# Kernel optimization log

Measured on AMD Instinct MI355X. Metric: run time of the kernel, lower is better.

Reference implementation:

```python
import jax, jax.numpy as jnp
from jax import lax
import numpy as np

D_MODEL = 1024
BATCH = 32
SEQ = 256
DEPTH = 4
DEC_BATCH = 4
DEC_SEQ = 2048
PAST_LEN = 512

GRID_W = 64
HEAD_DIM = 64
N_MOD = 6
EPS = 1e-6
ROPE_BASE = 10000.0
NEG = -1e30
MLA_HEADS = 12
Q_LORA = 384
KV_LORA = 256
QK_NOPE = 64
QK_ROPE = 32
V_DIM = 64
MLA_SCALE = (QK_NOPE + QK_ROPE) ** -0.5
MLA_QBLOCK = 128
POOL_WINDOWS = (2, 4, 8, 16)
POOL_GROUP = D_MODEL // 16
POOL_DIM = 4 * POOL_GROUP
NA_HEADS = 8
NA_KH_MAX = 8
NA_KW = 16
NA_QCB = 16
NA_KCB = 32
SWA_HEADS = 8
SWA_KV_HEADS = 2
SWA_GROUP = SWA_HEADS // SWA_KV_HEADS
SWA_WINDOW = 128
SWA_BLOCK = 128
D_FF = 2816
CONV_W = 3
EVEN_IN = Q_LORA + KV_LORA + QK_ROPE + POOL_DIM
ODD_IN = 3 * NA_HEADS * HEAD_DIM + (SWA_HEADS + 2 * SWA_KV_HEADS) * HEAD_DIM
MIX_WIDTH = MLA_HEADS * V_DIM + POOL_DIM
N_EVEN = (DEPTH + 1) // 2
N_ODD = DEPTH // 2


def rmsnorm(x, g):
    xf = x.astype(jnp.float32)
    y = xf * lax.rsqrt(jnp.mean(xf * xf, axis=-1, keepdims=True) + EPS)
    return (y * g.astype(jnp.float32)).astype(x.dtype)


def adaln(cvec, w_mod, b_mod):
    m = jax.nn.silu(cvec) @ w_mod + b_mod
    return m.reshape(cvec.shape[0], N_MOD, D_MODEL)[:, :, None, :]


def modulate(h, shift, scale):
    return h * (1 + scale) + shift


def rope_2d(x):
    n, r = x.shape[1], x.shape[-1]
    half = r // 2
    nf = half // 2
    t = jnp.arange(n)
    freqs = ROPE_BASE ** (-jnp.arange(nf, dtype=jnp.float32) / nf)

    def rot(xp, pos):
        ang = pos.astype(jnp.float32)[:, None] * freqs
        cos, sin = jnp.cos(ang)[:, None, :], jnp.sin(ang)[:, None, :]
        x1, x2 = xp[..., :nf], xp[..., nf:]
        return jnp.concatenate([x1 * cos - x2 * sin, x1 * sin + x2 * cos], axis=-1)

    out = jnp.concatenate([rot(x[..., :half], t // GRID_W), rot(x[..., half:], t % GRID_W)], axis=-1)
    return out.astype(x.dtype)


def attend(q, k, v, sink=None):
    d = q.shape[-1]
    s = jnp.einsum('bqhgd,bkhd->bhgqk', q, k).astype(jnp.float32) * (d ** -0.5)
    if sink is not None:
        sk = sink.reshape(1, SWA_KV_HEADS, SWA_GROUP, 1, 1).astype(jnp.float32)
        s = jnp.concatenate([s, jnp.broadcast_to(sk, s.shape[:-1] + (1,))], axis=-1)
    p = jax.nn.softmax(s, axis=-1)
    if sink is not None:
        p = p[..., :-1]
    return jnp.einsum('bhgqk,bkhd->bqhgd', p.astype(v.dtype), v)


def multiscale_pool(xp, w_pool, pool_scale):
    b, n, _ = xp.shape
    xf = xp.astype(jnp.float32)
    cs = jnp.concatenate([jnp.zeros_like(xf[:, :1]), jnp.cumsum(xf, axis=1)], axis=1)
    t = np.arange(n)
    outs = []
    for g, w in enumerate(POOL_WINDOWS):
        lo = np.clip(t - w // 2, 0, n)
        hi = np.clip(t + w // 2, 0, n)
        sl = slice(g * POOL_GROUP, (g + 1) * POOL_GROUP)
        seg = cs[:, :, sl]
        cnt = jnp.asarray((hi - lo).astype(np.float32))[None, :, None]
        outs.append((seg[:, hi] - seg[:, lo]) / cnt - xf[:, :, sl])
    p = jnp.stack(outs, axis=2)
    y = jnp.einsum('bngc,gcd->bngd', p, w_pool.astype(jnp.float32)).reshape(b, n, POOL_DIM)
    return (y * pool_scale.astype(jnp.float32)).astype(xp.dtype)


def mla_split(z):
    a = Q_LORA
    b_ = a + KV_LORA
    c_ = b_ + QK_ROPE
    return z[..., :a], z[..., a:b_], z[..., b_:c_], z[..., c_:]


def mla_queries(qa, g_q, w_uq, positional):
    b, n, _ = qa.shape
    q = (rmsnorm(qa, g_q) @ w_uq).reshape(b, n, MLA_HEADS, QK_NOPE + QK_ROPE)
    q_nope, q_rope = q[..., :QK_NOPE], q[..., QK_NOPE:]
    if positional:
        q_rope = rope_2d(q_rope)
    return q_nope, q_rope


def mla_expand(latent, w_ukv):
    b, n, _ = latent.shape
    kv = (latent[..., :KV_LORA] @ w_ukv).reshape(b, n, MLA_HEADS, QK_NOPE + V_DIM)
    return kv[..., :QK_NOPE], latent[..., KV_LORA:], kv[..., QK_NOPE:]


def mla_attend(q_nope, q_rope, k_nope, k_rope, v):
    s = (jnp.einsum('bqhd,bkhd->bhqk', q_nope, k_nope)
         + jnp.einsum('bqhr,bkr->bhqk', q_rope, k_rope)).astype(jnp.float32) * MLA_SCALE
    p = jax.nn.softmax(s, axis=-1).astype(v.dtype)
    return jnp.einsum('bhqk,bkhd->bqhd', p, v)


def even_context(h, w_in, g_q, g_kv, w_uq, w_ukv, w_pool, pool_scale, w_out):
    b, n, _ = h.shape
    qa, ckv, kr, xp = mla_split(h @ w_in)
    latent = jnp.concatenate([rmsnorm(ckv, g_kv), kr], axis=-1)
    q_nope, q_rope = mla_queries(qa, g_q, w_uq, False)
    k_nope, k_rope, v = mla_expand(latent, w_ukv)
    o = mla_attend(q_nope, q_rope, k_nope, k_rope, v).reshape(b, n, MLA_HEADS * V_DIM)
    y_pool = multiscale_pool(xp, w_pool, pool_scale)
    return jnp.concatenate([o, y_pool], axis=-1) @ w_out, latent


def even_latent(h, lat_ctx, w_in, g_q, g_kv, w_uq, w_ukv, w_pool, pool_scale, w_out):
    b, n, _ = h.shape
    qa, ckv, kr, xp = mla_split(h @ w_in)
    kr = rope_2d(kr[:, :, None, :])[:, :, 0, :]
    lat = jnp.concatenate([rmsnorm(ckv, g_kv), kr], axis=-1)
    q_nope, q_rope = mla_queries(qa, g_q, w_uq, True)
    k_nope, k_rope, v = mla_expand(jnp.concatenate([lat, lat_ctx.astype(lat.dtype)], axis=1), w_ukv)
    nb = n // MLA_QBLOCK
    qn_b = q_nope.reshape(b, nb, MLA_QBLOCK, MLA_HEADS, QK_NOPE).swapaxes(0, 1)
    qr_b = q_rope.reshape(b, nb, MLA_QBLOCK, MLA_HEADS, QK_ROPE).swapaxes(0, 1)
    o = lax.map(lambda qs: mla_attend(qs[0], qs[1], k_nope, k_rope, v), (qn_b, qr_b))
    o = o.swapaxes(0, 1).reshape(b, n, MLA_HEADS * V_DIM)
    y_pool = multiscale_pool(xp, w_pool, pool_scale)
    return jnp.concatenate([o, y_pool], axis=-1) @ w_out


def odd_split(z):
    b, n, _ = z.shape
    dna = NA_HEADS * HEAD_DIM
    dsq = SWA_HEADS * HEAD_DIM
    dkv = SWA_KV_HEADS * HEAD_DIM
    offs = [int(o) for o in np.cumsum([0, dna, dna, dna, dsq, dkv, dkv])]
    parts = [z[..., offs[i]:offs[i + 1]] for i in range(6)]
    q_na = parts[0].reshape(b, n, NA_HEADS, HEAD_DIM)
    k_na = parts[1].reshape(b, n, NA_HEADS, HEAD_DIM)
    v_na = parts[2].reshape(b, n, NA_HEADS, HEAD_DIM)
    q_sw = parts[3].reshape(b, n, SWA_KV_HEADS, SWA_GROUP, HEAD_DIM)
    k_sw = parts[4].reshape(b, n, SWA_KV_HEADS, HEAD_DIM)
    v_sw = parts[5].reshape(b, n, SWA_KV_HEADS, HEAD_DIM)
    return q_na, k_na, v_na, q_sw, k_sw, v_sw


def na_latent(q, k, v, k_ctx, v_ctx, rpb):
    b, n, hh, d = q.shape
    rows = n // GRID_W
    kh = min(NA_KH_MAX, rows)
    ncb = GRID_W // NA_QCB
    row_start = np.clip(np.arange(rows) - kh // 2, 0, rows - kh)
    dr_idx = row_start[:, None] + np.arange(kh)[None, :] - np.arange(rows)[:, None] + NA_KH_MAX - 1
    qcol = np.arange(GRID_W).reshape(ncb, NA_QCB)
    kcol_start = np.clip(np.arange(ncb) * NA_QCB - (NA_KCB - NA_QCB) // 2, 0, GRID_W - NA_KCB)
    kcol = kcol_start[:, None] + np.arange(NA_KCB)[None, :]
    qcol_start = np.clip(qcol - NA_KW // 2, 0, GRID_W - NA_KW)
    col_mask = (kcol[:, None, :] >= qcol_start[..., None]) & (kcol[:, None, :] < qcol_start[..., None] + NA_KW)
    dc_idx = np.clip(kcol[:, None, :] - qcol[..., None] + NA_KW - 1, 0, 2 * NA_KW - 2)
    kg = k.reshape(b, rows, GRID_W, hh, d)
    vg = v.reshape(b, rows, GRID_W, hh, d)
    qg = q.reshape(b, rows, ncb, NA_QCB, hh, d).swapaxes(0, 1)
    scale = d ** -0.5
    nloc = kh * NA_KCB
    mask = jnp.asarray(col_mask)[:, :, None, :]

    def row_block(args):
        q_r, r0, dr = args
        k_r = lax.dynamic_slice_in_dim(kg, r0, kh, axis=1)[:, :, kcol]
        v_r = lax.dynamic_slice_in_dim(vg, r0, kh, axis=1)[:, :, kcol]
        s_loc = jnp.einsum('bcqhd,bkcjhd->bhcqkj', q_r, k_r).astype(jnp.float32) * scale
        bias = rpb[:, dr[None, None, :, None], dc_idx[:, :, None, :]].astype(jnp.float32)
        s_loc = jnp.where(mask, s_loc + bias, NEG)
        s_ctx = jnp.einsum('bcqhd,blhd->bhcql', q_r, k_ctx).astype(jnp.float32) * scale
        s = jnp.concatenate([s_loc.reshape(b, hh, ncb, NA_QCB, nloc), s_ctx], axis=-1)
        p = jax.nn.softmax(s, axis=-1).astype(v.dtype)
        p_loc = p[..., :nloc].reshape(b, hh, ncb, NA_QCB, kh, NA_KCB)
        return (jnp.einsum('bhcqkj,bkcjhd->bcqhd', p_loc, v_r)
                + jnp.einsum('bhcql,blhd->bcqhd', p[..., nloc:], v_ctx))

    o = lax.map(row_block, (qg, jnp.asarray(row_start, jnp.int32), jnp.asarray(dr_idx, jnp.int32)))
    return o.swapaxes(0, 1).reshape(b, n, hh * d)


def swa_latent(q, k, v, k_ctx, v_ctx, sink):
    b, n, hk, g, d = q.shape
    nb = n // SWA_BLOCK
    span = SWA_BLOCK + 2 * SWA_WINDOW
    scale = d ** -0.5
    qb = q.reshape(b, nb, SWA_BLOCK, hk, g, d)
    padw = ((0, 0), (SWA_WINDOW, SWA_WINDOW), (0, 0), (0, 0))
    idx = np.arange(nb)[:, None] * SWA_BLOCK + np.arange(span)[None, :]
    kb = jnp.pad(k, padw)[:, idx]
    vb = jnp.pad(v, padw)[:, idx]
    tq = np.arange(nb)[:, None, None] * SWA_BLOCK + np.arange(SWA_BLOCK)[None, :, None]
    sk = np.arange(nb)[:, None, None] * SWA_BLOCK - SWA_WINDOW + np.arange(span)[None, None, :]
    band = (sk >= 0) & (sk < n) & (np.abs(tq - sk) <= SWA_WINDOW)
    s_loc = jnp.einsum('bnqhgd,bnkhd->bnhgqk', qb, kb).astype(jnp.float32) * scale
    s_loc = jnp.where(jnp.asarray(band)[None, :, None, None], s_loc, NEG)
    s_ctx = jnp.einsum('bnqhgd,blhd->bnhgql', qb, k_ctx).astype(jnp.float32) * scale
    s_sink = jnp.broadcast_to(sink.reshape(1, 1, hk, g, 1, 1).astype(jnp.float32), s_loc.shape[:-1] + (1,))
    s = jnp.concatenate([s_loc, s_ctx, s_sink], axis=-1)
    p = jax.nn.softmax(s, axis=-1).astype(v.dtype)
    o = (jnp.einsum('bnhgqk,bnkhd->bnqhgd', p[..., :span], vb)
         + jnp.einsum('bnhgql,blhd->bnqhgd', p[..., span:-1], v_ctx))
    return o.reshape(b, n, hk * g * d)


def odd_context(h, w_in, sink, w_out):
    b, n, _ = h.shape
    q_na, k_na, v_na, q_sw, k_sw, v_sw = odd_split(h @ w_in)
# ... rest of the reference not shown
```

## Files before the change

kernel.hip:

```cpp
#include <hip/hip_runtime.h>
#include <hip/hip_cooperative_groups.h>
#include <cstdio>
#include <cstdint>
namespace cg = cooperative_groups;
namespace pg8 {
#define PG8_LAS __attribute__((address_space(3)))
typedef unsigned short bf16_t;
typedef short bf16x8 __attribute__((ext_vector_type(8)));
typedef float f32x4 __attribute__((ext_vector_type(4)));
typedef unsigned u32x4 __attribute__((ext_vector_type(4)));
constexpr int BM = 256, BK = 64, HALF = 128, HTB = HALF * BK * 2  , STAGE_BYTES = 8 * HTB, NXCD = 8, WGM = 8;

__host__ __device__ __forceinline__ int lds_byte(int r, int c) { const int st = (r >> 4) * 2 + (c >> 5), rr = r & 15, cc = c & 31, ob = rr * 64 + cc * 2; return st * 1024 + (ob ^ (((ob >> 9) & 1) << 5)); }
__host__ __device__ __forceinline__ void stage_rc(int b, int& R, int& C) { const int st = b / 1024, sb = b % 1024, swz = sb ^ (((sb >> 9) & 1) << 5); R = (st >> 1) * 16 + swz / 64; C = (st & 1) * 32 + (swz % 64) / 2; }
__host__ __device__ __forceinline__ int perm32(int rho) { const int n = rho >> 4, i = rho & 15; return 8 * (i >> 2) + 4 * n + (i & 3); }

struct Unit { int pm, pn; };
struct Gemm { const bf16_t* A; const bf16_t* Bt; int M, N, K; };

struct StaticOrder {
    int nM, nN, nwg, G, c;
    __host__ __device__ void init(int M, int N, int G_, int c_) { nM = M / BM; nN = N / BM; nwg = nM * nN; G = G_; c = c_; }
    __host__ __device__ bool next(int i, Unit& u) const {
        const long L = (long)i * G + c; if (L >= nwg) return false;
// ... 208 lines not shown
#endif
struct Args { const float* in[28]; float* out; unsigned char* ws; };

__device__ __forceinline__ unsigned pk2(float lo, float hi) { f32x2_t v = {lo, hi}; bf16x2_t b = __builtin_convertvector(v, bf16x2_t); return __builtin_bit_cast(unsigned, b); }
__device__ __forceinline__ float bflo(unsigned u) { return __uint_as_float(u << 16); }
__device__ __forceinline__ float bfhi(unsigned u) { return __uint_as_float(u & 0xffff0000u); }
__device__ __forceinline__ void unpack8(const u32x4 w, float* f) { f[0] = bflo(w.x); f[1] = bfhi(w.x); f[2] = bflo(w.y); f[3] = bfhi(w.y); f[4] = bflo(w.z); f[5] = bfhi(w.z); f[6] = bflo(w.w); f[7] = bfhi(w.w); }
__device__ __forceinline__ u32x4 pack8(const float* f) { u32x4 w; w.x = pk2(f[0], f[1]); w.y = pk2(f[2], f[3]); w.z = pk2(f[4], f[5]); w.w = pk2(f[6], f[7]); return w; }
__device__ __forceinline__ float wave_sum(float v) {
#pragma unroll
    for (int o = 1; o < 64; o <<= 1) v += __shfl_xor(v, o);
    return v;
}
#define LDS_WAIT() asm volatile("s_waitcnt lgkmcnt(0)" ::: "memory")
__device__ __forceinline__ int vec_of_row(int m) { return m < NPR ? 0 : 1 + ((m - NPR) >> 11); }

__device__ __forceinline__ void tr_item(const float* __restrict__ W, int ldw, bf16* __restrict__ WT, int ldt, float* scr, int lane) {
    {
        f32x4 t[8];
#pragma unroll
        for (int i = 0; i < 8; ++i) t[i] = *(const f32x4*)(W + (size_t)(8 * i + (lane >> 3)) * ldw + 4 * (lane & 7));
#pragma unroll
        for (int i = 0; i < 8; ++i) { float* d = scr + (8 * i + (lane >> 3)) * 33 + 4 * (lane & 7); d[0] = t[i].x; d[1] = t[i].y; d[2] = t[i].z; d[3] = t[i].w; }
    }
    LDS_WAIT();
    const int c = lane & 7;
#pragma unroll
    for (int j = 0; j < 4; ++j) { const int n = (lane >> 3) + 8 * j; const float* s = scr + (8 * c) * 33 + n;
        u32x4 o; o.x = pk2(s[0 * 33], s[1 * 33]); o.y = pk2(s[2 * 33], s[3 * 33]); o.z = pk2(s[4 * 33], s[5 * 33]); o.w = pk2(s[6 * 33], s[7 * 33]);
        *(u32x4*)(WT + (size_t)n * ldt + 8 * c) = o; }
    LDS_WAIT();
}
__device__ __forceinline__ void tr_job(int r, const float* src, int ldw, int nblk, int col0, bf16* dst, int ldt, int row0, float* scr, int lane) {
    const int kb = r / nblk, nb = r % nblk;
    tr_item(src + (size_t)(64 * kb) * ldw + col0 + 32 * nb, ldw, dst + (size_t)(row0 + 32 * nb) * ldt + 64 * kb, ldt, scr, lane);
}

struct EpiRes {
    static constexpr bool PERM = false, AFTER_DRAIN = false;
    float* X; const float* gate;
    __device__ __forceinline__ void operator()(const pg8::f32x4 (&acc)[2][2][4][2], const pg8::Unit& u, int wr, int wc, int fr, int fq) const {
        const int rowt = u.pm * 256; const float* gp = gate + (size_t)vec_of_row(rowt) * 6144;
        const int col0 = u.pn * 256 + wc * 32 + 4 * fq;
        f32x4 gv[2][2];
#pragma unroll
        for (int bj = 0; bj < 2; ++bj)
#pragma unroll
            for (int n = 0; n < 2; ++n) gv[bj][n] = *(const f32x4*)(gp + col0 + bj * 128 + n * 16);
#pragma unroll
        for (int ai = 0; ai < 2; ++ai)
#pragma unroll
            for (int m = 0; m < 4; ++m) { float* xr = X + (size_t)(rowt + ai * 128 + wr * 64 + m * 16 + fr) * DM + col0;
#pragma unroll
                for (int bj = 0; bj < 2; ++bj)
#pragma unroll
                    for (int n = 0; n < 2; ++n) { f32x4 x = *(const f32x4*)(xr + bj * 128 + n * 16); x = x + gv[bj][n] * acc[ai][bj][m][n]; *(f32x4*)(xr + bj * 128 + n * 16) = x; } }
    }
};


__device__ __forceinline__ int uprow(int pm) { if (pm < 32) return pm * 256; const int q = pm - 32, b = q / 9, i = q - 9 * b; return NPR + b * 2048 + 254 * i - 1; }
struct UpOrder : pg8::StaticOrder {
    __device__ __forceinline__ size_t a_off(const pg8::Unit& u, int K) const { return (size_t)uprow(u.pm) * K * 2; }
};
struct OddOrder {
    int G, c; size_t a2, b2;
    __device__ __forceinline__ void init(int G_, int c_, size_t a2_, size_t b2_) { G = G_; c = c_; a2 = a2_; b2 = b2_; }
    __device__ __forceinline__ bool next(int i, pg8::Unit& u) const { const int L = i * G + c; if (L >= 768) return false;
        if (L < 576) { u.pm = L & 63; u.pn = L >> 6; } else { const int L2 = L - 576; u.pm = 1000 + (L2 >> 6); u.pn = L2 & 63; }
        return true; }
    __device__ __forceinline__ void a_ready(const pg8::Unit&) const {}
    __device__ __forceinline__ void done(const pg8::Unit&) const {}
    __device__ __forceinline__ size_t a_off(const pg8::Unit& u, int K) const { return u.pm < 1000 ? (size_t)u.pm * 256 * K * 2 : a2 + (size_t)(u.pm - 1000) * 256 * K * 2; }
    __device__ __forceinline__ size_t b_off(const pg8::Unit& u, int K) const { return u.pm < 1000 ? (size_t)u.pn * 256 * K * 2 : b2 + (size_t)u.pn * 256 * K * 2; }
};
struct EpiOdd {
    static constexpr bool PERM = true, AFTER_DRAIN = false;
    pg8::EpiBf16<0> e1, e2;
    __device__ __forceinline__ void operator()(const pg8::f32x4 (&acc)[2][2][4][2], const pg8::Unit& u, int wr, int wc, int fr, int fq) const {
        if (u.pm < 1000) e1(acc, u, wr, wc, fr, fq);
        else { pg8::Unit v = u; v.pm -= 1000; e2(acc, v, wr, wc, fr, fq); }
    }
};
#define PIN_F(x) asm("" : "+v"(x))
#define DPP_B(SRC, CTRL) __builtin_bit_cast(float, __builtin_amdgcn_mov_dpp(__builtin_bit_cast(int, (float)(SRC)), (CTRL), 0xf, 0xf, true))
#define DPP_F(OLD, SRC, CTRL) __builtin_bit_cast(float, __builtin_amdgcn_update_dpp(__builtin_bit_cast(int, (float)(OLD)), __builtin_bit_cast(int, (float)(SRC)), (CTRL), 0xf, 0xf, false))
struct EpiUpConv {
    static constexpr bool PERM = true, AFTER_DRAIN = false;
    bf16* ACT; const float* cw; const float* cb; float* xch;
    __device__ __forceinline__ void operator()(const pg8::f32x4 (&acc_)[2][2][4][2], const pg8::Unit& u, int wr, int wc, int fr, int fq) const {
        pg8::f32x4 (&A)[2][2][4][2] = const_cast<pg8::f32x4 (&)[2][2][4][2]>(acc_);
        const int pm = u.pm; const bool prompt = pm < 32; const int q = pm - 32, i9 = q - 9 * (q / 9);
        const int pos0 = prompt ? 0 : 254 * i9 - 1, L = prompt ? 256 : 2048, grow0 = uprow(pm);
        const int cbase = 32 * wc + 8 * fq;
        if (!prompt) {
#pragma unroll
            for (int ai = 0; ai < 2; ++ai)
#pragma unroll
                for (int m = 0; m < 4; ++m) { const int pos = pos0 + ai * 128 + wr * 64 + m * 16 + fr; const bool ok = (unsigned)pos < (unsigned)L;
#pragma unroll
                    for (int bj = 0; bj < 2; ++bj)
#pragma unroll
                        for (int n = 0; n < 2; ++n) { if (!ok) A[ai][bj][m][n] = (pg8::f32x4){0.f, 0.f, 0.f, 0.f}; } }
        }
#pragma unroll
        for (int ai = 0; ai < 2; ++ai)
#pragma unroll
            for (int bj = 0; bj < 2; ++bj)
#pragma unroll
                for (int n = 0; n < 2; ++n) {
                    if (fr == 0) *(pg8::f32x4*)(xch + ((0 * 2 + ai) * 2 + wr) * 256 + 128 * bj + cbase + 4 * n) = A[ai][bj][0][n];
                    if (fr == 15) *(pg8::f32x4*)(xch + ((1 * 2 + ai) * 2 + wr) * 256 + 128 * bj + cbase + 4 * n) = A[ai][bj][3][n];
                }
        asm volatile("s_waitcnt lgkmcnt(0)" ::: "memory"); __builtin_amdgcn_s_barrier(); asm volatile("" ::: "memory");
        const int fbase = 128 * u.pn + cbase;
#pragma unroll
        for (int n = 0; n < 2; ++n) {
            asm volatile("" ::: "memory");
            const int f = fbase + 4 * n;
            pg8::f32x4 w[2][3], bb[2];
#pragma unroll
            for (int bj = 0; bj < 2; ++bj) { bb[bj] = *(const pg8::f32x4*)(cb + bj * DFF + f);
#pragma unroll
                for (int t = 0; t < 3; ++t) w[bj][t] = *(const pg8::f32x4*)(cw + t * 2 * DFF + bj * DFF + f); }
#pragma unroll
            for (int ai = 0; ai < 2; ++ai) {
                asm volatile("" ::: "memory");
                pg8::f32x4 ab[2], be[2];
#pragma unroll
                for (int bj = 0; bj < 2; ++bj) {
                    const int co = 128 * bj + cbase + 4 * n;
                    if (wr == 1) ab[bj] = *(const pg8::f32x4*)(xch + ((1 * 2 + ai) * 2 + 0) * 256 + co);
                    else if (ai == 1) ab[bj] = *(const pg8::f32x4*)(xch + ((1 * 2 + 0) * 2 + 1) * 256 + co);
                    else ab[bj] = (pg8::f32x4){0.f, 0.f, 0.f, 0.f};
                    if (wr == 0) be[bj] = *(const pg8::f32x4*)(xch + ((0 * 2 + ai) * 2 + 1) * 256 + co);
                    else if (ai == 0) be[bj] = *(const pg8::f32x4*)(xch + ((0 * 2 + 1) * 2 + 0) * 256 + co);
                    else be[bj] = (pg8::f32x4){0.f, 0.f, 0.f, 0.f};
                }
#pragma unroll
                for (int m = 0; m < 4; ++m) {
                    float cv[2][4];
#pragma unroll
                    for (int bj = 0; bj < 2; ++bj)
#pragma unroll
                        for (int k = 0; k < 4; ++k) {
                            const float cur = A[ai][bj][m][n][k];
                            float up, dn;
                            if (m == 0) up = DPP_F(ab[bj][k], cur, 0x111);
                            else { const float t_ = DPP_B(A[ai][bj][m - 1][n][k], 0x10F); up = DPP_F(t_, cur, 0x111); }
                            if (m == 3) dn = DPP_F(be[bj][k], cur, 0x101);
                            else { const float t_ = DPP_B(A[ai][bj][m + 1][n][k], 0x11F); dn = DPP_F(t_, cur, 0x101); }
                            float r_ = __builtin_fmaf(w[bj][1][k], cur, bb[bj][k]); PIN_F(r_);
                            r_ = __builtin_fmaf(w[bj][0][k], up, r_); PIN_F(r_);
                            r_ = __builtin_fmaf(w[bj][2][k], dn, r_); PIN_F(r_);
                            cv[bj][k] = r_;
                        }
                    const int r = ai * 128 + wr * 64 + m * 16 + fr;
                    const bool okout = prompt || (r >= 1 && r <= 254 && pos0 + r < 2048);
                    if (okout) {
                        float o[4];
#pragma unroll
                        for (int k = 0; k < 4; ++k) { float t_ = cv[1][k] * (-LOG2E); PIN_F(t_); float d_ = __builtin_amdgcn_exp2f(t_) + 1.0f; PIN_F(d_);
                            float p_ = cv[0][k] * cv[1][k]; PIN_F(p_); float q_ = p_ * __builtin_amdgcn_rcpf(d_); PIN_F(q_); o[k] = q_; }
                        u32x2 pkd; pkd.x = pk2(o[0], o[1]); pkd.y = pk2(o[2], o[3]);
                        *(u32x2*)(ACT + (size_t)(grow0 + r) * DFF + f) = pkd;
                    }
                }
            }
        }
    }
};

__device__ __forceinline__ void norm_mod_rows(const float* __restrict__ xp, const float* __restrict__ xs, float* __restrict__ Xout, bf16* __restrict__ Hn,
                                              const float* __restrict__ g, const float* __restrict__ modsl, int shift_slot, int gw, int NGW, int lane) {
    for (int m0 = gw; m0 < NTOK / 2; m0 += NGW) {
        f32x4 v[2][4]; float ss[2];
#pragma unroll
        for (int h = 0; h < 2; ++h) { const int m = m0 + h * (NTOK / 2); const float* xr = (m < NPR) ? xp + (size_t)m * DM : xs + (size_t)(m - NPR) * DM; ss[h] = 0.f;
#pragma unroll
            for (int j = 0; j < 4; ++j) v[h][j] = *(const f32x4*)(xr + 4 * (lane + 64 * j)); }
#pragma unroll
        for (int h = 0; h < 2; ++h)
#pragma unroll
            for (int j = 0; j < 4; ++j) ss[h] += (v[h][j].x * v[h][j].x + v[h][j].y * v[h][j].y) + (v[h][j].z * v[h][j].z + v[h][j].w * v[h][j].w);
#pragma unroll
        for (int h = 0; h < 2; ++h) { const int m = m0 + h * (NTOK / 2);
            const float rstd = 1.0f / sqrtf(wave_sum(ss[h]) * (1.0f / DM) + EPS);
            const float* sh = modsl + (size_t)vec_of_row(m) * 6144 + shift_slot * 1024; const float* sc = sh + 1024;
#pragma unroll
            for (int j = 0; j < 4; ++j) { const int col = 4 * (lane + 64 * j);
                const f32x4 gg = *(const f32x4*)(g + col), s4 = *(const f32x4*)(sc + col), h4 = *(const f32x4*)(sh + col);
                const f32x4 hh = v[h][j] * rstd * gg * (s4 + 1.0f) + h4;
                u32x2 w; w.x = pk2(hh.x, hh.y); w.y = pk2(hh.z, hh.w); *(u32x2*)(Hn + (size_t)m * DM + col) = w;
                if (Xout) *(f32x4*)(Xout + (size_t)m * DM + col) = v[h][j]; } }
    }
}
__device__ __forceinline__ void final_norm_rows(const float* __restrict__ X, float* __restrict__ out, const float* __restrict__ g, int gw, int NGW, int lane) {
    for (int m0 = gw; m0 < NTOK / 2; m0 += NGW) {
        f32x4 v[2][4]; float ss[2];
#pragma unroll
        for (int h = 0; h < 2; ++h) { const float* xr = X + (size_t)(m0 + h * (NTOK / 2)) * DM; ss[h] = 0.f;
#pragma unroll
            for (int j = 0; j < 4; ++j) v[h][j] = *(const f32x4*)(xr + 4 * (lane + 64 * j)); }
#pragma unroll
        for (int h = 0; h < 2; ++h)
#pragma unroll
            for (int j = 0; j < 4; ++j) ss[h] += (v[h][j].x * v[h][j].x + v[h][j].y * v[h][j].y) + (v[h][j].z * v[h][j].z + v[h][j].w * v[h][j].w);
#pragma unroll
        for (int h = 0; h < 2; ++h) { const int m = m0 + h * (NTOK / 2); const float rstd = 1.0f / sqrtf(wave_sum(ss[h]) * (1.0f / DM) + EPS);
#pragma unroll
            for (int j = 0; j < 4; ++j) { const int col = 4 * (lane + 64 * j); const f32x4 gg = *(const f32x4*)(g + col); *(f32x4*)(out + (size_t)m * DM + col) = v[h][j] * rstd * gg; } }
    }
}

__device__ __forceinline__ void even_post(const bf16* __restrict__ Z, bf16* __restrict__ QAn, bf16* __restrict__ LATn, bf16* __restrict__ KR, bf16* __restrict__ MIX,
                                          float* __restrict__ out_lat, const float* __restrict__ cache_mla, const float* __restrict__ gq, const float* __restrict__ gkv,
                                          const float* __restrict__ tab8, int e, int gw, int NGW, int lane) {
    for (int m = gw; m < NKV; m += NGW) {
        if (m >= NTOK) {
            const int i = m - NTOK, b = i >> 9, t = i & 511; const float* src = cache_mla + ((size_t)(b * 2 + e) * 512 + t) * 288;
            const f32x4 v = *(const f32x4*)(src + 4 * lane); u32x2 w; w.x = pk2(v.x, v.y); w.y = pk2(v.z, v.w); *(u32x2*)(LATn + (size_t)m * 256 + 4 * lane) = w;
            if (lane < 8) { const f32x4 r = *(const f32x4*)(src + 256 + 4 * lane); u32x2 q; q.x = pk2(r.x, r.y); q.y = pk2(r.z, r.w); *(u32x2*)(KR + (size_t)m * 32 + 4 * lane) = q; }
            continue;
        }
        const bool prompt = m < NPR; const int b = prompt ? (m >> 8) : ((m - NPR) >> 11), t = prompt ? (m & 255) : ((m - NPR) & 2047);
        float f[16];
#pragma unroll
        for (int i = 0; i < 16; ++i) f[i] = 0.f;
        if (lane < 58) { const bf16* zr = Z + (size_t)m * DM + 16 * lane; unpack8(*(const u32x4*)zr, f); unpack8(*(const u32x4*)(zr + 8), f + 8); }
        float ss = 0.f;
#pragma unroll
        for (int i = 0; i < 16; ++i) ss += f[i] * f[i];
        const float ssq = wave_sum(lane < 24 ? ss : 0.f), sskv = wave_sum((lane >= 24 && lane < 40) ? ss : 0.f);
        const float rq = 1.0f / sqrtf(ssq * (1.0f / 384.0f) + EPS), rkv = 1.0f / sqrtf(sskv * (1.0f / 256.0f) + EPS);
        float* olat = out_lat + ((size_t)(b * 2 + e) * 256 + t) * 288;
        if (lane < 24) {
            float o[16];
#pragma unroll
            for (int i = 0; i < 16; ++i) o[i] = f[i] * rq * gq[16 * lane + i];
            bf16* d = QAn + (size_t)m * 384 + 16 * lane; *(u32x4*)d = pack8(o); *(u32x4*)(d + 8) = pack8(o + 8);
        } else if (lane < 40) {
            const int c0 = 16 * (lane - 24); float o[16];
#pragma unroll
            for (int i = 0; i < 16; ++i) o[i] = f[i] * rkv * gkv[c0 + i];
            bf16* d = LATn + (size_t)m * 256 + c0; *(u32x4*)d = pack8(o); *(u32x4*)(d + 8) = pack8(o + 8);
            if (prompt) {
// ... 32 lines not shown
            if (bt * 8 < hi - lo) {
                u32x4 q0[8], q1[8];
#pragma unroll
                for (int j = 0; j < 8; ++j) { int s_ = lo + bt * 8 + j; s_ = s_ < hi ? s_ : hi - 1; const bf16* zr = zc + (size_t)s_ * DM; q0[j] = *(const u32x4*)zr; q1[j] = *(const u32x4*)(zr + 8); }
#pragma unroll
                for (int j = 0; j < 8; ++j) { const float wv = (lo + bt * 8 + j) < hi ? 1.0f : 0.0f; float q[16]; unpack8(q0[j], q); unpack8(q1[j], q + 8);
#pragma unroll
                    for (int i = 0; i < 16; ++i) a[i] += wv * q[i]; }
            }
        }
        const float inv = 1.0f / (float)(hi - lo);
#pragma unroll
        for (int i = 0; i < 16; ++i) a[i] = a[i] * inv - f[i];
        bf16* d = MIX + (size_t)m * DM + 768 + 16 * cl; *(u32x4*)d = pack8(a); *(u32x4*)(d + 8) = pack8(a + 8);
    }
}

__device__ __forceinline__ void odd_post(bf16* __restrict__ Z, float* __restrict__ out_na, float* __restrict__ out_sw, const float* __restrict__ tab16, int e, int gw, int NGW, int lane) {
    for (int m = gw; m < NTOK; m += NGW) {
        bf16* zr = Z + (size_t)m * 2304;
        if (m < NPR) {
            const int b = m >> 8, t = m & 255; float f[16];
            { unpack8(*(const u32x4*)(zr + 512 + 16 * lane), f); unpack8(*(const u32x4*)(zr + 512 + 16 * lane + 8), f + 8);
              float* o = out_na + ((size_t)(b * 2 + e) * 256 + t) * 1024 + 16 * lane;
#pragma unroll
              for (int i = 0; i < 4; ++i) *(f32x4*)(o + 4 * i) = (f32x4){f[4 * i], f[4 * i + 1], f[4 * i + 2], f[4 * i + 3]}; }
            if (lane < 16) { unpack8(*(const u32x4*)(zr + 2048 + 16 * lane), f); unpack8(*(const u32x4*)(zr + 2048 + 16 * lane + 8), f + 8);
              float* o = out_sw + ((size_t)(b * 2 + e) * 256 + t) * 256 + 16 * lane;
#pragma unroll
              for (int i = 0; i < 4; ++i) *(f32x4*)(o + 4 * i) = (f32x4){f[4 * i], f[4 * i + 1], f[4 * i + 2], f[4 * i + 3]}; }
        } else if (lane < 4) {
            const int t = (m - NPR) & 2047, half = lane & 1, pos = half == 0 ? (t >> 6) : (t & 63);
            bf16* p = zr + 2048 + 32 * lane; float f[32], o[32];
#pragma unroll
            for (int i = 0; i < 4; ++i) unpack8(*(const u32x4*)(p + 8 * i), f + 8 * i);
#pragma unroll
            for (int i = 0; i < 16; ++i) { const float c = tab16[(pos * 16 + i) * 2], s = tab16[(pos * 16 + i) * 2 + 1]; o[i] = f[i] * c - f[i + 16] * s; o[i + 16] = f[i] * s + f[i + 16] * c; }
#pragma unroll
            for (int i = 0; i < 4; ++i) *(u32x4*)(p + 8 * i) = pack8(o + 8 * i);
        }
    }
}

template <int MODE>
__device__ __forceinline__ void mask_scale(f32x16& s, int kb  , int qpos, float scale, float sl2, const float* __restrict__ rpb, float& mx) {
#pragma unroll
    for (int r = 0; r < 16; ++r) {
        float v;
        if constexpr (MODE == 0) { v = s[r]; }
        else {
            const int kpos = kb + 16 * (r >> 3) + (r & 7);
            if constexpr (MODE == 1) {
                const int krow = kpos >> 6, kcol = kpos & 63, qrow = qpos >> 6, qcol = qpos & 63;
                int qcs = qcol - 8; qcs = qcs < 0 ? 0 : (qcs > 48 ? 48 : qcs);
                const bool valid = (kcol >= qcs) && (kcol < qcs + 16);
                int dc = kcol - qcol + 15; dc = dc < 0 ? 0 : (dc > 30 ? 30 : dc);
                int dr = krow - qrow + 7; dr = dr < 0 ? 0 : (dr > 14 ? 14 : dr);
                const float bias = rpb[dr * 31 + dc];
                const bool rowok = (krow - qrow + 7 >= 0) && (krow - qrow + 7 <= 14);
                v = (valid && rowok) ? (s[r] * scale + bias) * LOG2E : -INFINITY;
            } else {
                const int d = qpos - kpos; const bool valid = (d <= 128) && (d >= -128);
                v = valid ? s[r] * sl2 : -INFINITY;
            }
        }
        s[r] = v; mx = fmaxf(mx, v);
    }
}

template <int DQ, int MODE  , bool ROPE, bool MLA>
__device__ __forceinline__ void attn_block(
    const bf16* __restrict__ Qp, int qld, int qpos0,
    const bf16* __restrict__ K0, int k0ld, const bf16* __restrict__ K0r, const bf16* __restrict__ V0t, int v0ld, int s0row, int s0nt, int s0pos,
    const bf16* __restrict__ K1, int k1ld, const bf16* __restrict__ K1r, const bf16* __restrict__ V1t, int v1ld, int s1row, int s1nt,
    int my_lo, int my_hi, int na_r0  ,
    float scale, bool has_sink, float sink, const float* __restrict__ rpb, const float* __restrict__ tab,
    bf16* __restrict__ Op, int old, unsigned char* ldsb, int wave, int tid_in)
{
    int tid = tid_in; asm volatile("" : "+v"(tid));
    constexpr int NC = DQ / 16, QLD = DQ + 8, HALF = DQ / 2, KRS = DQ * 2 + 16, VRS = 144, KBUF = 64 * KRS, VBUF = 64 * VRS, STG = KBUF + VBUF;
    const int lane = tid & 63, r32 = lane & 31, hi = lane >> 5;
    bf16* qs = (bf16*)(ldsb + wave * 6656);
    unsigned char* kv = ldsb + 53248;
    const int lrow = tid >> 3, lch = tid & 7;
    u32x4 gk, gr, gv, hk, hr, hv;
    gr = (u32x4){0, 0, 0, 0}; hr = gr;
#define AB_GLOAD(T, GK, GR, GV) do { const int t_ = (T); const bool in1_ = t_ >= s0nt; const int tt_ = in1_ ? t_ - s0nt : t_; const int krow_ = (in1_ ? s1row : s0row) + 64 * tt_; \
        GK = *(const u32x4*)((in1_ ? K1 : K0) + (size_t)(krow_ + lrow) * (in1_ ? k1ld : k0ld) + 8 * lch); \
        if constexpr (MLA) { if (tid < 256) GR = *(const u32x4*)((in1_ ? K1r : K0r) + (size_t)(krow_ + (tid >> 2)) * 32 + 8 * (tid & 3)); } \
        GV = *(const u32x4*)((in1_ ? V1t : V0t) + (size_t)lrow * (in1_ ? v1ld : v0ld) + krow_ + 8 * lch); } while (0)
#define AB_LSTORE(B, GK, GR, GV) do { unsigned char* kb_ = kv + (B) * STG; *(u32x4*)(kb_ + lrow * KRS + 16 * lch) = GK; \
        if constexpr (MLA) { if (tid < 256) *(u32x4*)(kb_ + (tid >> 2) * KRS + 128 + 16 * (tid & 3)) = GR; } \
        *(u32x4*)(kb_ + KBUF + lrow * VRS + 16 * lch) = GV; } while (0)
    const int nt_e = s0nt + s1nt;
    AB_GLOAD(0, gk, gr, gv); if (nt_e > 1) AB_GLOAD(1, hk, hr, hv);
    {
        const bf16* src = Qp + (size_t)r32 * qld + hi * HALF;
        float f[HALF];
#pragma unroll
        for (int i = 0; i < HALF / 8; ++i) unpack8(*(const u32x4*)(src + 8 * i), f + 8 * i);
        if constexpr (ROPE) {
            const int qp_ = qpos0 + r32;
            if constexpr (MLA) {
                if (hi == 1) {
                    const int pr_ = qp_ >> 6, pc_ = qp_ & 63;
#pragma unroll
                    for (int i = 0; i < 8; ++i) {
                        const float c = tab[(pr_ * 8 + i) * 2], s = tab[(pr_ * 8 + i) * 2 + 1]; const float x1 = f[16 + i], x2 = f[24 + i]; f[16 + i] = x1 * c - x2 * s; f[24 + i] = x1 * s + x2 * c;
                        const float c2 = tab[(pc_ * 8 + i) * 2], s2 = tab[(pc_ * 8 + i) * 2 + 1]; const float y1 = f[32 + i], y2 = f[40 + i]; f[32 + i] = y1 * c2 - y2 * s2; f[40 + i] = y1 * s2 + y2 * c2;
                    }
                }
            } else {
                const int pos = hi == 0 ? (qp_ >> 6) : (qp_ & 63);
#pragma unroll
                for (int i = 0; i < 16; ++i) { const float c = tab[(pos * 16 + i) * 2], s = tab[(pos * 16 + i) * 2 + 1]; const float x1 = f[i], x2 = f[16 + i]; f[i] = x1 * c - x2 * s; f[16 + i] = x1 * s + x2 * c; }
            }
        }
#pragma unroll
        for (int i = 0; i < HALF / 8; ++i) *(u32x4*)(qs + r32 * QLD + hi * HALF + 8 * i) = pack8(f + 8 * i);
    }
    LDS_WAIT();
    bf16x8 qf[NC];
#pragma unroll
    for (int c = 0; c < NC; ++c) qf[c] = *(const bf16x8*)(qs + r32 * QLD + 16 * c + 8 * hi);
    LDS_WAIT();
    const int pr = (r32 & ~12) | ((r32 & 4) << 1) | ((r32 & 8) >> 1);
    f32x16 o0, o1;
#pragma unroll
    for (int r = 0; r < 16; ++r) { o0[r] = 0.f; o1[r] = 0.f; }
    float mrun = -1e30f, lrun = 0.f;
    const int nt = s0nt + s1nt;
    const float sl2 = scale * LOG2E;
    const int qpos = qpos0 + r32;
#define AB_ACT(T) ((MODE == 0) || ((T) >= s0nt) || ((T) >= my_lo && (T) <= my_hi))
#define AB_QK(T, SA, SB) do { const unsigned char* kq_ = kv + ((T) % 3) * STG; \
        _Pragma("unroll") for (int r = 0; r < 16; ++r) { SA[r] = 0.f; SB[r] = 0.f; } \
        _Pragma("unroll") for (int c = 0; c < NC; ++c) { \
            const bf16x8 ka_ = *(const bf16x8*)(kq_ + pr * KRS + (16 * c + 8 * hi) * 2); \
            const bf16x8 kc_ = *(const bf16x8*)(kq_ + (32 + pr) * KRS + (16 * c + 8 * hi) * 2); \
            SA = __builtin_amdgcn_mfma_f32_32x32x16_bf16(ka_, qf[c], SA, 0, 0, 0); \
            SB = __builtin_amdgcn_mfma_f32_32x32x16_bf16(kc_, qf[c], SB, 0, 0, 0); } } while (0)
#define AB_STEP(T, SA, SB, NA_, NB_, GK, GR, GV) do { const int t = (T); \
        if (t + 2 < nt) AB_LSTORE((t + 2) % 3, GK, GR, GV); \
        if (t + 4 < nt) AB_GLOAD(t + 4, GK, GR, GV); \
        if (t + 1 < nt && AB_ACT(t + 1)) AB_QK(t + 1, NA_, NB_); \
        if (AB_ACT(t)) { \
            const unsigned char* vb = kv + (t % 3) * STG + KBUF; \
            float mx = -INFINITY, mulf; \
            if (MODE != 0 && t < s0nt) { const int kb0 = s0pos + 64 * t + 8 * hi; \
                mask_scale<MODE>(SA, kb0, qpos, scale, sl2, rpb, mx); mask_scale<MODE>(SB, kb0 + 32, qpos, scale, sl2, rpb, mx); mulf = 1.0f; } \
            else { mask_scale<0>(SA, 0, qpos, scale, sl2, rpb, mx); mask_scale<0>(SB, 0, qpos, scale, sl2, rpb, mx); mx *= sl2; mulf = sl2; } \
            mx = fmaxf(mx, __shfl_xor(mx, 32)); \
            const float mnew = fmaxf(mrun, mx), alpha = __builtin_amdgcn_exp2f(mrun - mnew); mrun = mnew; \
            float ps = 0.f; \
            _Pragma("unroll") for (int r = 0; r < 16; ++r) { const float p = __builtin_amdgcn_exp2f(__builtin_fmaf(SA[r], mulf, -mnew)); SA[r] = p; ps += p; } \
            _Pragma("unroll") for (int r = 0; r < 16; ++r) { const float p = __builtin_amdgcn_exp2f(__builtin_fmaf(SB[r], mulf, -mnew)); SB[r] = p; ps += p; } \
            lrun = lrun * alpha + ps; \
            if (__any(alpha != 1.0f)) { _Pragma("unroll") for (int r = 0; r < 16; ++r) { o0[r] *= alpha; o1[r] *= alpha; } } \
            u32x4 w0, w1, w2, w3; \
            w0.x = pk2(SA[0], SA[1]); w0.y = pk2(SA[2], SA[3]); w0.z = pk2(SA[4], SA[5]); w0.w = pk2(SA[6], SA[7]); \
            w1.x = pk2(SA[8], SA[9]); w1.y = pk2(SA[10], SA[11]); w1.z = pk2(SA[12], SA[13]); w1.w = pk2(SA[14], SA[15]); \
            w2.x = pk2(SB[0], SB[1]); w2.y = pk2(SB[2], SB[3]); w2.z = pk2(SB[4], SB[5]); w2.w = pk2(SB[6], SB[7]); \
            w3.x = pk2(SB[8], SB[9]); w3.y = pk2(SB[10], SB[11]); w3.z = pk2(SB[12], SB[13]); w3.w = pk2(SB[14], SB[15]); \
            const bf16x8 p0 = __builtin_bit_cast(bf16x8, w0), p1 = __builtin_bit_cast(bf16x8, w1), p2 = __builtin_bit_cast(bf16x8, w2), p3 = __builtin_bit_cast(bf16x8, w3); \
            const unsigned char* va = vb + r32 * VRS + 16 * hi; const unsigned char* vc = va + 32 * VRS; \
            o0 = __builtin_amdgcn_mfma_f32_32x32x16_bf16(*(const bf16x8*)(va), p0, o0, 0, 0, 0); \
            o1 = __builtin_amdgcn_mfma_f32_32x32x16_bf16(*(const bf16x8*)(vc), p0, o1, 0, 0, 0); \
            o0 = __builtin_amdgcn_mfma_f32_32x32x16_bf16(*(const bf16x8*)(va + 32), p1, o0, 0, 0, 0); \
            o1 = __builtin_amdgcn_mfma_f32_32x32x16_bf16(*(const bf16x8*)(vc + 32), p1, o1, 0, 0, 0); \
            o0 = __builtin_amdgcn_mfma_f32_32x32x16_bf16(*(const bf16x8*)(va + 64), p2, o0, 0, 0, 0); \
            o1 = __builtin_amdgcn_mfma_f32_32x32x16_bf16(*(const bf16x8*)(vc + 64), p2, o1, 0, 0, 0); \
            o0 = __builtin_amdgcn_mfma_f32_32x32x16_bf16(*(const bf16x8*)(va + 96), p3, o0, 0, 0, 0); \
            o1 = __builtin_amdgcn_mfma_f32_32x32x16_bf16(*(const bf16x8*)(vc + 96), p3, o1, 0, 0, 0); \
        } \
        asm volatile("s_waitcnt lgkmcnt(0)\n\ts_barrier" ::: "memory"); } while (0)
    f32x16 sA, sB, sC, sD;
    AB_LSTORE(0, gk, gr, gv); if (nt > 1) AB_LSTORE(1, hk, hr, hv);
    if (nt > 2) AB_GLOAD(2, gk, gr, gv);
    if (nt > 3) AB_GLOAD(3, hk, hr, hv);
    asm volatile("s_waitcnt lgkmcnt(0)\n\ts_barrier" ::: "memory");
    if (AB_ACT(0)) AB_QK(0, sA, sB);
    for (int tt = 0; tt < nt; tt += 2) {
        AB_STEP(tt, sA, sB, sC, sD, gk, gr, gv);
        if (tt + 1 < nt) AB_STEP(tt + 1, sC, sD, sA, sB, hk, hr, hv);
    }
#undef AB_STEP
#undef AB_QK
#undef AB_ACT
#undef AB_GLOAD
#undef AB_LSTORE
    lrun += __shfl_xor(lrun, 32);
    if (has_sink) lrun += __builtin_amdgcn_exp2f(sink * LOG2E - mrun);
    const float inv = 1.0f / lrun;
    bf16* op = Op + (size_t)r32 * old + 4 * hi;
#pragma unroll
    for (int g = 0; g < 4; ++g) {
        u32x2 a; a.x = pk2(o0[4 * g] * inv, o0[4 * g + 1] * inv); a.y = pk2(o0[4 * g + 2] * inv, o0[4 * g + 3] * inv); *(u32x2*)(op + 8 * g) = a;
        u32x2 b; b.x = pk2(o1[4 * g] * inv, o1[4 * g + 1] * inv); b.y = pk2(o1[4 * g + 2] * inv, o1[4 * g + 3] * inv); *(u32x2*)(op + 32 + 8 * g) = b;
    }
}


#define XB_TMO      128
#define XB_XCNT(j)  (256  + 64 * (j))
#define XB_XSUB(j)  (1280 + 64 * (j))
#define XB_XGEN(j)  (2304 + 64 * (j))
#define XB_TOP      3328
#define XB_TOPGEN   3392
#define XCD_BAR_WORDS 3456
#define XB_SPIN_CAP (1u << 18)

__device__ __forceinline__ unsigned xb_ld(unsigned* p)              { return __hip_atomic_load(p, __ATOMIC_RELAXED, __HIP_MEMORY_SCOPE_AGENT); }
__device__ __forceinline__ unsigned xb_add(unsigned* p, unsigned v) { return __hip_atomic_fetch_add(p, v, __ATOMIC_RELAXED, __HIP_MEMORY_SCOPE_AGENT); }
__device__ __forceinline__ unsigned xb_xcc_id() { return (unsigned)__builtin_amdgcn_s_getreg((3 << 11) | 20) & 0xFu; }
#define XB_SPIN(cond, bar) do { unsigned _sp = 0; while (cond) { __builtin_amdgcn_s_sleep(1); \
    if ((++_sp & 255u) == 0u) { if (xb_ld(&(bar)[XB_TMO])) break; if (_sp > XB_SPIN_CAP) { atomicAdd(&(bar)[XB_TMO], 1u); break; } } } } while (0)

struct XcdBarrier {
    unsigned* bar; unsigned x;
    volatile LAS unsigned* st;
};

__device__ __forceinline__ XcdBarrier xcd_barrier_post(unsigned* bar, volatile LAS unsigned* st) {
    XcdBarrier b; b.bar = bar; b.x = xb_xcc_id(); b.st = st;
    if (threadIdx.x == 0) (void)xb_add(&bar[XB_XCNT(b.x)], 1u);
    return b;
}
__device__ __forceinline__ void xcd_barrier_complete(unsigned* bar, unsigned x, unsigned& nloc, unsigned& nx) {
    const unsigned G = gridDim.x * gridDim.y * gridDim.z;
    unsigned sum, cnt, mine, sp = 0u;
    for (;;) {
        sum = 0u; cnt = 0u; mine = 0u;
#pragma nounroll
        for (unsigned j = 0; j < 16; ++j) { const unsigned c = xb_ld(&bar[XB_XCNT(j)]); sum += c; cnt += (c > 0u) ? 1u : 0u; mine = (j == x) ? c : mine; }
        if (sum == G) break;
        __builtin_amdgcn_s_sleep(1);
        if ((++sp & 255u) == 0u) { if (xb_ld(&bar[XB_TMO])) break; if (sp > XB_SPIN_CAP) { atomicAdd(&bar[XB_TMO], 1u); break; } }
    }
    nloc = mine > 0u ? mine : 1u; nx = cnt > 0u ? cnt : 1u;
}

__device__ __forceinline__ void xcd_barrier(const XcdBarrier& b) {
    asm volatile("s_waitcnt vmcnt(0)" ::: "memory");
    __syncthreads();
    if (threadIdx.x == 0) {
        unsigned* bar = b.bar; const unsigned bx = (unsigned)__builtin_amdgcn_readfirstlane((int)xb_xcc_id());
        __builtin_amdgcn_s_waitcnt(0);
        unsigned nloc = b.st[0], nx = b.st[1];
        if (nloc == 0u) { xcd_barrier_complete(bar, bx, nloc, nx); b.st[0] = nloc; b.st[1] = nx; }
        const unsigned old = xb_add(&bar[XB_XSUB(bx)], 1u);
        const unsigned gen = old / nloc;
        if (old + 1u == (gen + 1u) * nloc) {
            __builtin_amdgcn_fence(__ATOMIC_RELEASE, "agent");
            asm volatile("s_waitcnt vmcnt(0)" ::: "memory");
            const unsigned og = xb_add(&bar[XB_TOP], 1u);
            const unsigned tg = og / nx;
            if (og + 1u == (tg + 1u) * nx) xb_add(&bar[XB_TOPGEN], 1u);
            else XB_SPIN(xb_ld(&bar[XB_TOPGEN]) == tg, bar);
            __builtin_amdgcn_fence(__ATOMIC_ACQUIRE, "agent");
            xb_add(&bar[XB_XGEN(bx)], 1u);
            asm volatile("s_waitcnt vmcnt(0)" ::: "memory");
        } else {
            XB_SPIN(xb_ld(&bar[XB_XGEN(bx)]) == gen, bar);
            __builtin_amdgcn_fence(__ATOMIC_ACQUIRE, "agent");
            asm volatile("s_waitcnt vmcnt(0)" ::: "memory");
        }
    }
// ... 251 lines not shown
```

Measured before the change: 2.788 ms.

## Shorten attention KV prefetch depth, batch LDS fragment loads, simplify conv-FFN epilogue

```diff
diff --git a/kernel.hip b/kernel.hip
--- a/kernel.hip
+++ b/kernel.hip
@@ -314,7 +314,6 @@
         else { pg8::Unit v = u; v.pm -= 1000; e2(acc, v, wr, wc, fr, fq); }
     }
 };
-#define PIN_F(x) asm("" : "+v"(x))
 #define DPP_B(SRC, CTRL) __builtin_bit_cast(float, __builtin_amdgcn_mov_dpp(__builtin_bit_cast(int, (float)(SRC)), (CTRL), 0xf, 0xf, true))
 #define DPP_F(OLD, SRC, CTRL) __builtin_bit_cast(float, __builtin_amdgcn_update_dpp(__builtin_bit_cast(int, (float)(OLD)), __builtin_bit_cast(int, (float)(SRC)), (CTRL), 0xf, 0xf, false))
 struct EpiUpConv {
@@ -382,18 +381,14 @@
                             else { const float t_ = DPP_B(A[ai][bj][m - 1][n][k], 0x10F); up = DPP_F(t_, cur, 0x111); }
                             if (m == 3) dn = DPP_F(be[bj][k], cur, 0x101);
                             else { const float t_ = DPP_B(A[ai][bj][m + 1][n][k], 0x11F); dn = DPP_F(t_, cur, 0x101); }
-                            float r_ = __builtin_fmaf(w[bj][1][k], cur, bb[bj][k]); PIN_F(r_);
-                            r_ = __builtin_fmaf(w[bj][0][k], up, r_); PIN_F(r_);
-                            r_ = __builtin_fmaf(w[bj][2][k], dn, r_); PIN_F(r_);
-                            cv[bj][k] = r_;
+                            cv[bj][k] = w[bj][0][k] * up + w[bj][1][k] * cur + w[bj][2][k] * dn + bb[bj][k];
                         }
                     const int r = ai * 128 + wr * 64 + m * 16 + fr;
                     const bool okout = prompt || (r >= 1 && r <= 254 && pos0 + r < 2048);
                     if (okout) {
                         float o[4];
 #pragma unroll
-                        for (int k = 0; k < 4; ++k) { float t_ = cv[1][k] * (-LOG2E); PIN_F(t_); float d_ = __builtin_amdgcn_exp2f(t_) + 1.0f; PIN_F(d_);
-                            float p_ = cv[0][k] * cv[1][k]; PIN_F(p_); float q_ = p_ * __builtin_amdgcn_rcpf(d_); PIN_F(q_); o[k] = q_; }
+                        for (int k = 0; k < 4; ++k) o[k] = cv[0][k] * cv[1][k] * __builtin_amdgcn_rcpf(1.0f + __expf(-cv[1][k]));
                         u32x2 pkd; pkd.x = pk2(o[0], o[1]); pkd.y = pk2(o[2], o[3]);
                         *(u32x2*)(ACT + (size_t)(grow0 + r) * DFF + f) = pkd;
                     }
@@ -592,9 +587,47 @@
     const int lane = tid & 63, r32 = lane & 31, hi = lane >> 5;
     bf16* qs = (bf16*)(ldsb + wave * 6656);
     unsigned char* kv = ldsb + 53248;
+    {
+        const bf16* src = Qp + (size_t)r32 * qld + hi * HALF;
+        float f[HALF];
+#pragma unroll
+        for (int i = 0; i < HALF / 8; ++i) unpack8(*(const u32x4*)(src + 8 * i), f + 8 * i);
+        if constexpr (ROPE) {
+            const int qp_ = qpos0 + r32;
+            if constexpr (MLA) {
+                if (hi == 1) {
+                    const int pr_ = qp_ >> 6, pc_ = qp_ & 63;
+#pragma unroll
+                    for (int i = 0; i < 8; ++i) {
+                        const float c = tab[(pr_ * 8 + i) * 2], s = tab[(pr_ * 8 + i) * 2 + 1]; const float x1 = f[16 + i], x2 = f[24 + i]; f[16 + i] = x1 * c - x2 * s; f[24 + i] = x1 * s + x2 * c;
+                        const float c2 = tab[(pc_ * 8 + i) * 2], s2 = tab[(pc_ * 8 + i) * 2 + 1]; const float y1 = f[32 + i], y2 = f[40 + i]; f[32 + i] = y1 * c2 - y2 * s2; f[40 + i] = y1 * s2 + y2 * c2;
+                    }
+                }
+            } else {
+                const int pos = hi == 0 ? (qp_ >> 6) : (qp_ & 63);
+#pragma unroll
+                for (int i = 0; i < 16; ++i) { const float c = tab[(pos * 16 + i) * 2], s = tab[(pos * 16 + i) * 2 + 1]; const float x1 = f[i], x2 = f[16 + i]; f[i] = x1 * c - x2 * s; f[16 + i] = x1 * s + x2 * c; }
+            }
+        }
+#pragma unroll
+        for (int i = 0; i < HALF / 8; ++i) *(u32x4*)(qs + r32 * QLD + hi * HALF + 8 * i) = pack8(f + 8 * i);
+    }
+    LDS_WAIT();
+    bf16x8 qf[NC];
+#pragma unroll
+    for (int c = 0; c < NC; ++c) qf[c] = *(const bf16x8*)(qs + r32 * QLD + 16 * c + 8 * hi);
+    LDS_WAIT();
+    const int pr = (r32 & ~12) | ((r32 & 4) << 1) | ((r32 & 8) >> 1);
+    f32x16 o0, o1;
+#pragma unroll
+    for (int r = 0; r < 16; ++r) { o0[r] = 0.f; o1[r] = 0.f; }
+    float mrun = -1e30f, lrun = 0.f;
+    const int nt = s0nt + s1nt;
+    const float sl2 = scale * LOG2E;
+    const int qpos = qpos0 + r32;
     const int lrow = tid >> 3, lch = tid & 7;
-    u32x4 gk, gr, gv, hk, hr, hv;
-    gr = (u32x4){0, 0, 0, 0}; hr = gr;
+    u32x4 gk, gr, gv;
+    gr = (u32x4){0, 0, 0, 0};
 #define AB_GLOAD(T, GK, GR, GV) do { const int t_ = (T); const bool in1_ = t_ >= s0nt; const int tt_ = in1_ ? t_ - s0nt : t_; const int krow_ = (in1_ ? s1row : s0row) + 64 * tt_; \
         GK = *(const u32x4*)((in1_ ? K1 : K0) + (size_t)(krow_ + lrow) * (in1_ ? k1ld : k0ld) + 8 * lch); \
         if constexpr (MLA) { if (tid < 256) GR = *(const u32x4*)((in1_ ? K1r : K0r) + (size_t)(krow_ + (tid >> 2)) * 32 + 8 * (tid & 3)); } \
@@ -602,60 +635,26 @@
 #define AB_LSTORE(B, GK, GR, GV) do { unsigned char* kb_ = kv + (B) * STG; *(u32x4*)(kb_ + lrow * KRS + 16 * lch) = GK; \
         if constexpr (MLA) { if (tid < 256) *(u32x4*)(kb_ + (tid >> 2) * KRS + 128 + 16 * (tid & 3)) = GR; } \
         *(u32x4*)(kb_ + KBUF + lrow * VRS + 16 * lch) = GV; } while (0)
-    const int nt_e = s0nt + s1nt;
-    AB_GLOAD(0, gk, gr, gv); if (nt_e > 1) AB_GLOAD(1, hk, hr, hv);
-    {
-        const bf16* src = Qp + (size_t)r32 * qld + hi * HALF;
-        float f[HALF];
-#pragma unroll
-        for (int i = 0; i < HALF / 8; ++i) unpack8(*(const u32x4*)(src + 8 * i), f + 8 * i);
-        if constexpr (ROPE) {
-            const int qp_ = qpos0 + r32;
-            if constexpr (MLA) {
-                if (hi == 1) {
-                    const int pr_ = qp_ >> 6, pc_ = qp_ & 63;
-#pragma unroll
-                    for (int i = 0; i < 8; ++i) {
-                        const float c = tab[(pr_ * 8 + i) * 2], s = tab[(pr_ * 8 + i) * 2 + 1]; const float x1 = f[16 + i], x2 = f[24 + i]; f[16 + i] = x1 * c - x2 * s; f[24 + i] = x1 * s + x2 * c;
-                        const float c2 = tab[(pc_ * 8 + i) * 2], s2 = tab[(pc_ * 8 + i) * 2 + 1]; const float y1 = f[32 + i], y2 = f[40 + i]; f[32 + i] = y1 * c2 - y2 * s2; f[40 + i] = y1 * s2 + y2 * c2;
-                    }
-                }
-            } else {
-                const int pos = hi == 0 ? (qp_ >> 6) : (qp_ & 63);
-#pragma unroll
-                for (int i = 0; i < 16; ++i) { const float c = tab[(pos * 16 + i) * 2], s = tab[(pos * 16 + i) * 2 + 1]; const float x1 = f[i], x2 = f[16 + i]; f[i] = x1 * c - x2 * s; f[16 + i] = x1 * s + x2 * c; }
-            }
-        }
-#pragma unroll
-        for (int i = 0; i < HALF / 8; ++i) *(u32x4*)(qs + r32 * QLD + hi * HALF + 8 * i) = pack8(f + 8 * i);
-    }
-    LDS_WAIT();
-    bf16x8 qf[NC];
-#pragma unroll
-    for (int c = 0; c < NC; ++c) qf[c] = *(const bf16x8*)(qs + r32 * QLD + 16 * c + 8 * hi);
-    LDS_WAIT();
-    const int pr = (r32 & ~12) | ((r32 & 4) << 1) | ((r32 & 8) >> 1);
-    f32x16 o0, o1;
-#pragma unroll
-    for (int r = 0; r < 16; ++r) { o0[r] = 0.f; o1[r] = 0.f; }
-    float mrun = -1e30f, lrun = 0.f;
-    const int nt = s0nt + s1nt;
-    const float sl2 = scale * LOG2E;
-    const int qpos = qpos0 + r32;
 #define AB_ACT(T) ((MODE == 0) || ((T) >= s0nt) || ((T) >= my_lo && (T) <= my_hi))
 #define AB_QK(T, SA, SB) do { const unsigned char* kq_ = kv + ((T) % 3) * STG; \
+        bf16x8 kfr_[2 * NC];     \
+        _Pragma("unroll") for (int c = 0; c < NC; ++c) { \
+            kfr_[2 * c] = *(const bf16x8*)(kq_ + pr * KRS + (16 * c + 8 * hi) * 2); \
+            kfr_[2 * c + 1] = *(const bf16x8*)(kq_ + (32 + pr) * KRS + (16 * c + 8 * hi) * 2); } \
+        asm volatile("s_waitcnt lgkmcnt(0)" ::: "memory"); \
         _Pragma("unroll") for (int r = 0; r < 16; ++r) { SA[r] = 0.f; SB[r] = 0.f; } \
         _Pragma("unroll") for (int c = 0; c < NC; ++c) { \
-            const bf16x8 ka_ = *(const bf16x8*)(kq_ + pr * KRS + (16 * c + 8 * hi) * 2); \
-            const bf16x8 kc_ = *(const bf16x8*)(kq_ + (32 + pr) * KRS + (16 * c + 8 * hi) * 2); \
-            SA = __builtin_amdgcn_mfma_f32_32x32x16_bf16(ka_, qf[c], SA, 0, 0, 0); \
-            SB = __builtin_amdgcn_mfma_f32_32x32x16_bf16(kc_, qf[c], SB, 0, 0, 0); } } while (0)
+            SA = __builtin_amdgcn_mfma_f32_32x32x16_bf16(kfr_[2 * c], qf[c], SA, 0, 0, 0); \
+            SB = __builtin_amdgcn_mfma_f32_32x32x16_bf16(kfr_[2 * c + 1], qf[c], SB, 0, 0, 0); } } while (0)
 #define AB_STEP(T, SA, SB, NA_, NB_, GK, GR, GV) do { const int t = (T); \
         if (t + 2 < nt) AB_LSTORE((t + 2) % 3, GK, GR, GV); \
-        if (t + 4 < nt) AB_GLOAD(t + 4, GK, GR, GV); \
+        if (t + 3 < nt) AB_GLOAD(t + 3, GK, GR, GV); \
         if (t + 1 < nt && AB_ACT(t + 1)) AB_QK(t + 1, NA_, NB_); \
         if (AB_ACT(t)) { \
             const unsigned char* vb = kv + (t % 3) * STG + KBUF; \
+            const unsigned char* va = vb + r32 * VRS + 16 * hi; const unsigned char* vc = va + 32 * VRS; \
+            bf16x8 vfr_[8];     \
+            _Pragma("unroll") for (int j = 0; j < 4; ++j) { vfr_[2 * j] = *(const bf16x8*)(va + 32 * j); vfr_[2 * j + 1] = *(const bf16x8*)(vc + 32 * j); } \
             float mx = -INFINITY, mulf; \
             if (MODE != 0 && t < s0nt) { const int kb0 = s0pos + 64 * t + 8 * hi; \
                 mask_scale<MODE>(SA, kb0, qpos, scale, sl2, rpb, mx); mask_scale<MODE>(SB, kb0 + 32, qpos, scale, sl2, rpb, mx); mulf = 1.0f; } \
@@ -673,26 +672,25 @@
             w2.x = pk2(SB[0], SB[1]); w2.y = pk2(SB[2], SB[3]); w2.z = pk2(SB[4], SB[5]); w2.w = pk2(SB[6], SB[7]); \
             w3.x = pk2(SB[8], SB[9]); w3.y = pk2(SB[10], SB[11]); w3.z = pk2(SB[12], SB[13]); w3.w = pk2(SB[14], SB[15]); \
             const bf16x8 p0 = __builtin_bit_cast(bf16x8, w0), p1 = __builtin_bit_cast(bf16x8, w1), p2 = __builtin_bit_cast(bf16x8, w2), p3 = __builtin_bit_cast(bf16x8, w3); \
-            const unsigned char* va = vb + r32 * VRS + 16 * hi; const unsigned char* vc = va + 32 * VRS; \
-            o0 = __builtin_amdgcn_mfma_f32_32x32x16_bf16(*(const bf16x8*)(va), p0, o0, 0, 0, 0); \
-            o1 = __builtin_amdgcn_mfma_f32_32x32x16_bf16(*(const bf16x8*)(vc), p0, o1, 0, 0, 0); \
-            o0 = __builtin_amdgcn_mfma_f32_32x32x16_bf16(*(const bf16x8*)(va + 32), p1, o0, 0, 0, 0); \
-            o1 = __builtin_amdgcn_mfma_f32_32x32x16_bf16(*(const bf16x8*)(vc + 32), p1, o1, 0, 0, 0); \
-            o0 = __builtin_amdgcn_mfma_f32_32x32x16_bf16(*(const bf16x8*)(va + 64), p2, o0, 0, 0, 0); \
-            o1 = __builtin_amdgcn_mfma_f32_32x32x16_bf16(*(const bf16x8*)(vc + 64), p2, o1, 0, 0, 0); \
-            o0 = __builtin_amdgcn_mfma_f32_32x32x16_bf16(*(const bf16x8*)(va + 96), p3, o0, 0, 0, 0); \
-            o1 = __builtin_amdgcn_mfma_f32_32x32x16_bf16(*(const bf16x8*)(vc + 96), p3, o1, 0, 0, 0); \
+            o0 = __builtin_amdgcn_mfma_f32_32x32x16_bf16(vfr_[0], p0, o0, 0, 0, 0); \
+            o1 = __builtin_amdgcn_mfma_f32_32x32x16_bf16(vfr_[1], p0, o1, 0, 0, 0); \
+            o0 = __builtin_amdgcn_mfma_f32_32x32x16_bf16(vfr_[2], p1, o0, 0, 0, 0); \
+            o1 = __builtin_amdgcn_mfma_f32_32x32x16_bf16(vfr_[3], p1, o1, 0, 0, 0); \
+            o0 = __builtin_amdgcn_mfma_f32_32x32x16_bf16(vfr_[4], p2, o0, 0, 0, 0); \
+            o1 = __builtin_amdgcn_mfma_f32_32x32x16_bf16(vfr_[5], p2, o1, 0, 0, 0); \
+            o0 = __builtin_amdgcn_mfma_f32_32x32x16_bf16(vfr_[6], p3, o0, 0, 0, 0); \
+            o1 = __builtin_amdgcn_mfma_f32_32x32x16_bf16(vfr_[7], p3, o1, 0, 0, 0); \
         } \
         asm volatile("s_waitcnt lgkmcnt(0)\n\ts_barrier" ::: "memory"); } while (0)
     f32x16 sA, sB, sC, sD;
-    AB_LSTORE(0, gk, gr, gv); if (nt > 1) AB_LSTORE(1, hk, hr, hv);
+    AB_GLOAD(0, gk, gr, gv); AB_LSTORE(0, gk, gr, gv);
+    if (nt > 1) { AB_GLOAD(1, gk, gr, gv); AB_LSTORE(1, gk, gr, gv); }
     if (nt > 2) AB_GLOAD(2, gk, gr, gv);
-    if (nt > 3) AB_GLOAD(3, hk, hr, hv);
     asm volatile("s_waitcnt lgkmcnt(0)\n\ts_barrier" ::: "memory");
     if (AB_ACT(0)) AB_QK(0, sA, sB);
     for (int tt = 0; tt < nt; tt += 2) {
         AB_STEP(tt, sA, sB, sC, sD, gk, gr, gv);
-        if (tt + 1 < nt) AB_STEP(tt + 1, sC, sD, sA, sB, hk, hr, hv);
+        if (tt + 1 < nt) AB_STEP(tt + 1, sC, sD, sA, sB, gk, gr, gv);
     }
 #undef AB_STEP
 #undef AB_QK
```

Result: no change. 2.743 ms, median of 2 (-1.6%).
